# Optimization experiments

Measured on AMD Instinct MI355X. Metric: run time of the kernel, lower is better.

The kernel has to match this reference:

```python
"""Interleaved hybrid backbone for a flow-matching generator over latent tokens.

Layer i uses token mixer (i mod 2): 0 -> multi-scale pooling mixer (PoolFormer style),
1 -> multi-head latent attention (DeepSeek-V3 style, low-rank q/kv, decoupled 2-D axial
rotary key). Every layer is followed by a dense SwiGLU FFN. Every sub-layer uses sandwich
RMSNorm with adaLN shift/scale/gate from SiLU(c) (latent) or SiLU(c_ctx) (context).
Context tokens are an un-noised prefix through the same weights: they read only context,
while latent tokens read context + latent.

Inputs:  x (BATCH, SEQ, D_MODEL), c (BATCH, D_MODEL), ctx (BATCH, CTX_LEN, D_MODEL),
         c_ctx (D_MODEL,), plus per-layer parameters.
Output:  latent stream (BATCH, SEQ, D_MODEL).
"""
import jax, jax.numpy as jnp
from jax import lax

D_MODEL = 2048
BATCH = 2
SEQ = 8192
DEPTH = 4

GRID_W = 64
CTX_LEN = 256
N_MIXERS = 2
N_POOL_LAYERS = (DEPTH + 1) // 2
N_MLA_LAYERS = DEPTH // 2
POOL_WINDOWS = (2, 4, 8, 16)
POOL_GROUPS = len(POOL_WINDOWS)
POOL_GW = D_MODEL // POOL_GROUPS
N_HEADS = 16
Q_LORA = 512
KV_LORA = 512
QK_NOPE = 128
ROPE_DIM = 64
AXIS_DIM = ROPE_DIM // 2
V_DIM = 128
QK_DIM = QK_NOPE + ROPE_DIM
ATTN_SCALE = QK_DIM ** -0.5
ROPE_BASE = 10000.0
Q_BLOCK = 128
D_FF = ((8 * D_MODEL // 3 + 255) // 256) * 256
RMS_EPS = 1e-6
N_MOD = 6


def rmsnorm(x, g):
    xf = x.astype(jnp.float32)
    xf = xf * lax.rsqrt(jnp.mean(xf * xf, axis=-1, keepdims=True) + RMS_EPS)
    return (xf * g.astype(jnp.float32)).astype(x.dtype)


def modulate(h, shift, scale):
    return h * (1.0 + scale) + shift


def swiglu(u, w1, w3, w2):
    return (jax.nn.silu(u @ w1) * (u @ w3)) @ w2


def axial_rope_tables(L):
    """cos/sin of shape (L, 2, AXIS_DIM//2): axis 0 = row angles, axis 1 = column angles."""
    rows = L // GRID_W
    row = jnp.repeat(jnp.arange(rows, dtype=jnp.float32), GRID_W)
    col = jnp.tile(jnp.arange(GRID_W, dtype=jnp.float32), rows)
    inv = ROPE_BASE ** (-jnp.arange(0, AXIS_DIM, 2, dtype=jnp.float32) / AXIS_DIM)
    ang = jnp.stack([row[:, None] * inv, col[:, None] * inv], axis=1)
    return jnp.cos(ang), jnp.sin(ang)


def apply_axial_rope(x, cos, sin):
    """x: (B, L, [H,] ROPE_DIM); first half of dims rotated by row, second by column."""
    extra = x.ndim - 3
    half = AXIS_DIM // 2
    xs = x.reshape(x.shape[:-1] + (2, 2, half))
    bshape = (cos.shape[0],) + (1,) * extra + (2, half)
    c = cos.reshape(bshape).astype(x.dtype)
    s = sin.reshape(bshape).astype(x.dtype)
    x1, x2 = xs[..., 0, :], xs[..., 1, :]
    out = jnp.stack([x1 * c - x2 * s, x2 * c + x1 * s], axis=-2)
    return out.reshape(x.shape)


def pool_mixer(u, w, scale):
    """Multi-scale centred mean pooling minus identity, per-group linear map, channel scale.
    u: (B, L, D); w: (G, GW, GW); scale: (D,)."""
    B, L, D = u.shape
    t = jnp.arange(L)
    uf = u.astype(jnp.float32)
    csum = jnp.concatenate([jnp.zeros((B, 1, D), jnp.float32), lax.cumsum(uf, axis=1)], axis=1)
    outs = []
    for g, win in enumerate(POOL_WINDOWS):
        lo = jnp.clip(t - win // 2, 0, L)
        hi = jnp.clip(t + win // 2, 0, L)
        cs_g = csum[..., g * POOL_GW:(g + 1) * POOL_GW]
        cnt = (hi - lo).astype(jnp.float32)[None, :, None]
        outs.append((cs_g[:, hi] - cs_g[:, lo]) / cnt - uf[..., g * POOL_GW:(g + 1) * POOL_GW])
    pooled = jnp.stack(outs, axis=2).astype(u.dtype)
    y = jnp.einsum('blgc,gcd->blgd', pooled, w).reshape(B, L, D)
    return y * scale


def mla_queries(u, w_dq, q_norm, w_uq):
    B, L, _ = u.shape
    q = (rmsnorm(u @ w_dq, q_norm) @ w_uq).reshape(B, L, N_HEADS, QK_DIM)
    return q[..., :QK_NOPE], q[..., QK_NOPE:]


def mla_keys_values(u, w_dkv, kv_norm, w_ukv):
    B, L, _ = u.shape
    ckv = u @ w_dkv
    c_kv, k_rope = ckv[..., :KV_LORA], ckv[..., KV_LORA:]
    kv = (rmsnorm(c_kv, kv_norm) @ w_ukv).reshape(B, L, N_HEADS, QK_NOPE + V_DIM)
    return kv[..., :QK_NOPE], k_rope, kv[..., QK_NOPE:]


def attend(q_nope, q_rope, k_nope, k_rope, v):
    """q_*: (B, Q, H, .); k_nope, v: (B, K, H, .); k_rope shared over heads: (B, K, ROPE_DIM)."""
    s = jnp.einsum('bqhd,bkhd->bhqk', q_nope, k_nope) + jnp.einsum('bqhr,bkr->bhqk', q_rope, k_rope)
    p = jax.nn.softmax(s.astype(jnp.float32) * ATTN_SCALE, axis=-1).astype(v.dtype)
    return jnp.einsum('bhqk,bkhd->bqhd', p, v)


def blocked_attention(q_nope, q_rope, k_nope, k_rope, v):
    """Dense bidirectional attention swept over 128-query blocks."""
    B, L = q_nope.shape[:2]
    nb = L // Q_BLOCK

    def blocks(a):
        return jnp.moveaxis(a.reshape((B, nb, Q_BLOCK) + a.shape[2:]), 1, 0)

    out = lax.map(lambda qs: attend(qs[0], qs[1], k_nope, k_rope, v), (blocks(q_nope), blocks(q_rope)))
    return jnp.moveaxis(out, 0, 1).reshape(B, L, N_HEADS * V_DIM)


def mla_mixer(u, uc, cos, sin, w_dqkv, q_norm, w_uq, kv_norm, w_ukv, w_o, ctx_out):
    w_dq, w_dkv = w_dqkv[:, :Q_LORA], w_dqkv[:, Q_LORA:]
    qn, qr = mla_queries(u, w_dq, q_norm, w_uq)
    kn, kr, v = mla_keys_values(u, w_dkv, kv_norm, w_ukv)
    qr = apply_axial_rope(qr, cos, sin)
    kr = apply_axial_rope(kr, cos, sin)
    kn_c, kr_c, v_c = mla_keys_values(uc, w_dkv, kv_norm, w_ukv)
    k_nope = jnp.concatenate([kn_c, kn], axis=1)
    k_rope = jnp.concatenate([kr_c, kr], axis=1)
    vv = jnp.concatenate([v_c, v], axis=1)
    y = blocked_attention(qn, qr, k_nope, k_rope, vv) @ w_o
    yc = None
    if ctx_out:
        B, C = uc.shape[:2]
        qn_c, qr_c = mla_queries(uc, w_dq, q_norm, w_uq)
        yc = attend(qn_c, qr_c, kn_c, kr_c, v_c).reshape(B, C, N_HEADS * V_DIM) @ w_o
    return y, yc


def setup_inputs(seed: int = 0) -> dict:
    key = jax.random.key(seed)
    ks = jax.random.split(key, 18)
    D = D_MODEL

    def nrm(k, shape, scale):
        return jax.random.normal(k, shape, jnp.float32) * scale

    return {
        "x": nrm(ks[0], (BATCH, SEQ, D), 1.0),
        "c": nrm(ks[1], (BATCH, D), 1.0),
        "ctx": nrm(ks[2], (BATCH, CTX_LEN, D), 1.0),
        "c_ctx": nrm(ks[3], (D,), 1.0),
        "ada_w": nrm(ks[4], (DEPTH, D, N_MOD * D), 0.5 * D ** -0.5),
        "ada_b": nrm(ks[5], (DEPTH, N_MOD * D), 0.01),
        "norm_g": 1.0 + nrm(ks[6], (DEPTH, 4, D), 0.05),
        "pool_w": nrm(ks[7], (N_POOL_LAYERS, POOL_GROUPS, POOL_GW, POOL_GW), POOL_GW ** -0.5),
        "pool_scale": 1.0 + nrm(ks[8], (N_POOL_LAYERS, D), 0.1),
        "mla_w_dqkv": nrm(ks[9], (N_MLA_LAYERS, D, Q_LORA + KV_LORA + ROPE_DIM), D ** -0.5),
        "mla_q_norm": 1.0 + nrm(ks[10], (N_MLA_LAYERS, Q_LORA), 0.05),
        "mla_w_uq": nrm(ks[11], (N_MLA_LAYERS, Q_LORA, N_HEADS * QK_DIM), Q_LORA ** -0.5),
        "mla_kv_norm": 1.0 + nrm(ks[12], (N_MLA_LAYERS, KV_LORA), 0.05),
        "mla_w_ukv": nrm(ks[13], (N_MLA_LAYERS, KV_LORA, N_HEADS * (QK_NOPE + V_DIM)), KV_LORA ** -0.5),
        "mla_w_o": nrm(ks[14], (N_MLA_LAYERS, N_HEADS * V_DIM, D), (N_HEADS * V_DIM) ** -0.5),
        "ffn_w1": nrm(ks[15], (DEPTH, D, D_FF), D ** -0.5),
        "ffn_w3": nrm(ks[16], (DEPTH, D, D_FF), D ** -0.5),
        "ffn_w2": nrm(ks[17], (DEPTH, D_FF, D), D_FF ** -0.5),
    }


def reference(x, c, ctx, c_ctx, ada_w, ada_b, norm_g, pool_w, pool_scale, mla_w_dqkv, mla_q_norm,
              mla_w_uq, mla_kv_norm, mla_w_ukv, mla_w_o, ffn_w1, ffn_w3, ffn_w2):
    L = x.shape[1]
    cos, sin = axial_rope_tables(L)
    s_lat = jax.nn.silu(c)[:, None, :]
    s_ctx = jax.nn.silu(c_ctx)[None, None, :]
    h, hc = x, ctx
    for i in range(DEPTH):
        ctx_out = i < DEPTH - 1
        use_pool = i % N_MIXERS == 0
        j = i // N_MIXERS
        mod = jnp.split(s_lat @ ada_w[i] + ada_b[i], N_MOD, axis=-1)
        mod_c = jnp.split(s_ctx @ ada_w[i] + ada_b[i], N_MOD, axis=-1)
        u = modulate(rmsnorm(h, norm_g[i, 0]), mod[0], mod[1])
        if use_pool:
            y = pool_mixer(u, pool_w[j], pool_scale[j])
            if ctx_out:
                uc = modulate(rmsnorm(hc, norm_g[i, 0]), mod_c[0], mod_c[1])
                yc = pool_mixer(uc, pool_w[j], pool_scale[j])
        else:
            uc = modulate(rmsnorm(hc, norm_g[i, 0]), mod_c[0], mod_c[1])
            y, yc = mla_mixer(u, uc, cos, sin, mla_w_dqkv[j], mla_q_norm[j], mla_w_uq[j],
                              mla_kv_norm[j], mla_w_ukv[j], mla_w_o[j], ctx_out)
        h = h + mod[2] * rmsnorm(y, norm_g[i, 1])
        u = modulate(rmsnorm(h, norm_g[i, 2]), mod[3], mod[4])
        h = h + mod[5] * rmsnorm(swiglu(u, ffn_w1[i], ffn_w3[i], ffn_w2[i]), norm_g[i, 3])
        if ctx_out:
            hc = hc + mod_c[2] * rmsnorm(yc, norm_g[i, 1])
            uc = modulate(rmsnorm(hc, norm_g[i, 2]), mod_c[3], mod_c[4])
            hc = hc + mod_c[5] * rmsnorm(swiglu(uc, ffn_w1[i], ffn_w3[i], ffn_w2[i]), norm_g[i, 3])
    return h
```

## Files before the change

kernel.hip:

```cpp
#include <hip/hip_runtime.h>
#include <cstdio>
#include <cstdint>

#ifndef MK_PER_PHASE
#define MK_PER_PHASE 0
#endif

#ifndef PROBE_DBL
#define PROBE_DBL 0
#endif
#define LAS __attribute__((address_space(3)))
#define GAS __attribute__((address_space(1)))
typedef unsigned short bf16_t;
typedef short bf16x8 __attribute__((ext_vector_type(8)));
typedef short s16x4 __attribute__((ext_vector_type(4)));
typedef float f32x4 __attribute__((ext_vector_type(4)));
typedef float f32x2 __attribute__((ext_vector_type(2)));
typedef float f32x16 __attribute__((ext_vector_type(16)));
typedef unsigned u32x4 __attribute__((ext_vector_type(4)));
typedef unsigned u32x2 __attribute__((ext_vector_type(2)));

constexpr int D = 2048, SEQ = 8192, NB = 2, CTXL = 256, TL = NB * SEQ, TC = NB * CTXL, T = TL + TC;
constexpr int DFF = 5632, NH = 16, QKD = 192, NOPE = 128, ROPED = 64, VD = 128, QL = 512, KVL = 512;
constexpr int NDQKV = 1280;
// ... 346 lines not shown
        SLOAD(SO, KROW(j + SDEPTH)); SBAR();
        pv_d0(o, vb0, pa0, pa1, pa2, pa3); partialSM(pB0, pB1, m_reg, mnB, alB);
        __syncthreads(); SWAIT(); SWRITE(0, SE);
        RESC(alB); __syncthreads();
        SBAR(); qkt(pA0, pA1, K_lds, qr, r32, hi);
        finishSM(pB0, pB1, alB, l_reg, pa0, pa1, pa2, pa3); SBAR();
        if (SDEPTH == 1 || j + 3 < NT) SLOAD(SE, KROW(j + 1 + SDEPTH)); SBAR();
        pv_d0(o, vb0 + SHM_V, pa0, pa1, pa2, pa3); partialSM(pA0, pA1, m_reg, mnA, alA);
        __syncthreads(); SWAIT(); SWRITE(1, SO);
        RESC(alA); __syncthreads();
    }
    SBAR(); qkt(pB0, pB1, K_lds + SHM_K, qr, r32, hi);
    finishSM(pA0, pA1, alA, l_reg, pa0, pa1, pa2, pa3); SBAR();
    pv_d0(o, vb0, pa0, pa1, pa2, pa3); partialSM(pB0, pB1, m_reg, mnB, alB);
    __syncthreads(); RESC(alB);
    finishSM(pB0, pB1, alB, l_reg, pa0, pa1, pa2, pa3); SBAR();
    pv_d0(o, vb0 + SHM_V, pa0, pa1, pa2, pa3);
    if (hi == 0) li_l[r32] = l_reg; asm volatile("s_waitcnt lgkmcnt(0)" ::: "memory");
    float rli[16];
#pragma unroll
    for (int r = 0; r < 16; ++r) rli[r] = __builtin_amdgcn_rcpf(li_l[crow(r, hi)]);
    bf16_t* Ow = U.Ob + (size_t)(wid * QBLK) * D;
#pragma unroll
    for (int r = 0; r < 16; ++r) { const int orow = crow(r, hi);
#pragma unroll
        for (int d0 = 0; d0 < 4; ++d0) Ow[(size_t)orow * D + d0 * 32 + r32] = (bf16_t)(cvt_pk_bf16(o[d0][r] * rli[r], 0.f) & 0xffffu); }
    __syncthreads();
#undef KROW
#undef SLOAD
#undef SWRITE
#undef SWAIT
#undef RESC
}
}
constexpr size_t MiB = 1u << 20;
constexpr size_t WS_CTL = 0;
constexpr size_t WS_MOD = 64 * 1024;
constexpr size_t WS_SSQ = 1 * MiB;
constexpr size_t CTL_ZERO_BYTES = 3 * MiB;
constexpr size_t WS_ROPE = 3 * MiB;
constexpr size_t WS_W13 = 4 * MiB;
constexpr size_t WS_W2 = 180 * MiB;
constexpr size_t WS_WPOOL = 268 * MiB;
constexpr size_t WS_WDQKV = 272 * MiB;
constexpr size_t WS_WUP = 282 * MiB;
constexpr size_t WS_WO = 296 * MiB;
constexpr size_t WS_H = 312 * MiB;
constexpr size_t WS_U = 444 * MiB;
constexpr size_t WS_Y = 510 * MiB;
constexpr size_t WS_P = 576 * MiB;
constexpr size_t WS_G = 642 * MiB;
constexpr size_t WS_CQKV = 824 * MiB;
constexpr size_t WS_Q = 866 * MiB;
constexpr size_t WS_KV = 965 * MiB;
constexpr size_t WS_KR = 1097 * MiB;
constexpr size_t WS_YP = 1100 * MiB;
constexpr size_t WS_END = 1148 * MiB;
static_assert(WS_W13 + (size_t)4 * 11264 * 2048 * 2 <= WS_W2 && WS_W2 + (size_t)4 * 2048 * 5632 * 2 <= WS_WPOOL && WS_H + (size_t)T * D * 4 <= WS_U && WS_U + (size_t)T * D * 2 <= WS_Y, "ws map");
static_assert(WS_G + (size_t)T * DFF * 2 <= WS_CQKV && WS_CQKV + (size_t)T * NDQKV * 2 <= WS_Q && WS_Q + (size_t)T * NQ * 2 <= WS_KV && WS_KV + (size_t)T * NKV * 2 <= WS_KR && WS_KR + (size_t)T * ROPED * 2 <= WS_YP && WS_YP + (size_t)11 * TC * D * 4 <= WS_END, "ws map");
static_assert(WS_MOD + (size_t)4 * 3 * NMOD * 4 <= WS_SSQ && WS_SSQ + (size_t)16 * T * 4 <= CTL_ZERO_BYTES, "ctl map");
constexpr int CW_TMO = 0, CW_BAR = 4096;

constexpr int RING_BYTES = 131072, MISC_OFF = RING_BYTES, LDS_BYTES = 147456;
static_assert(att::LDS_BYTES <= RING_BYTES, "attention LDS");

#define XB_TMO      128
#define XB_XCNT(j)  (256  + 64 * (j))
#define XB_XSUB(j)  (1280 + 64 * (j))
#define XB_XGEN(j)  (2304 + 64 * (j))
#define XB_TOP      3328
#define XB_TOPGEN   3392
#define XCD_BAR_WORDS 3456
#define XB_SPIN_CAP (1u << 22)
__device__ __forceinline__ unsigned xb_ld(unsigned* p)              { return __hip_atomic_load(p, __ATOMIC_RELAXED, __HIP_MEMORY_SCOPE_AGENT); }
__device__ __forceinline__ unsigned xb_add(unsigned* p, unsigned v) { return __hip_atomic_fetch_add(p, v, __ATOMIC_RELAXED, __HIP_MEMORY_SCOPE_AGENT); }
__device__ __forceinline__ unsigned xb_xcc_id() { return (unsigned)__builtin_amdgcn_s_getreg((3 << 11) | 20) & 0xFu; }
#define XB_SPIN(cond, bar) do { unsigned _sp = 0; while (cond) { __builtin_amdgcn_s_sleep(1); \
    if ((++_sp & 255u) == 0u) { if (xb_ld(&(bar)[XB_TMO])) break; if (_sp > XB_SPIN_CAP) { atomicAdd(&(bar)[XB_TMO], 1u); break; } } } } while (0)
struct XcdBarrier { unsigned* bar; unsigned x; volatile LAS unsigned* st; };
__device__ __forceinline__ XcdBarrier xcd_barrier_post(unsigned* bar, volatile LAS unsigned* st) {
    XcdBarrier b; b.bar = bar; b.x = xb_xcc_id(); b.st = st;
    if (threadIdx.x == 0) (void)xb_add(&bar[XB_XCNT(b.x)], 1u);
    return b;
}
__device__ __forceinline__ void xcd_barrier_complete(unsigned* bar, unsigned x, unsigned& nloc, unsigned& nx) {
    const unsigned G = gridDim.x * gridDim.y * gridDim.z;
    unsigned sum, cnt, mine, sp = 0u;
    for (;;) {
        sum = 0u; cnt = 0u; mine = 0u;
#pragma unroll
        for (unsigned j = 0; j < 16; ++j) { const unsigned c = xb_ld(&bar[XB_XCNT(j)]); sum += c; cnt += (c > 0u) ? 1u : 0u; mine = (j == x) ? c : mine; }
        if (sum == G) break;
        __builtin_amdgcn_s_sleep(1);
        if ((++sp & 255u) == 0u) { if (xb_ld(&bar[XB_TMO])) break; if (sp > XB_SPIN_CAP) { atomicAdd(&bar[XB_TMO], 1u); break; } }
    }
    nloc = mine > 0u ? mine : 1u; nx = cnt > 0u ? cnt : 1u;
}
__device__ __forceinline__ void xcd_barrier(const XcdBarrier& b) {
    asm volatile("s_waitcnt vmcnt(0)" ::: "memory");
    __syncthreads();
    if (threadIdx.x == 0) {
        unsigned* bar = b.bar;
        __builtin_amdgcn_s_waitcnt(0);
        unsigned nloc = b.st[0], nx = b.st[1];
        if (nloc == 0u) { xcd_barrier_complete(bar, b.x, nloc, nx); b.st[0] = nloc; b.st[1] = nx; }
        const unsigned old = xb_add(&bar[XB_XSUB(b.x)], 1u);
        const unsigned gen = old / nloc;
        if (old + 1u == (gen + 1u) * nloc) {
            __builtin_amdgcn_fence(__ATOMIC_RELEASE, "agent");
            asm volatile("s_waitcnt vmcnt(0)" ::: "memory");
            const unsigned og = xb_add(&bar[XB_TOP], 1u);
            const unsigned tg = og / nx;
            if (og + 1u == (tg + 1u) * nx) xb_add(&bar[XB_TOPGEN], 1u);
            else XB_SPIN(xb_ld(&bar[XB_TOPGEN]) == tg, bar);
            __builtin_amdgcn_fence(__ATOMIC_ACQUIRE, "agent");
            xb_add(&bar[XB_XGEN(b.x)], 1u);
            asm volatile("s_waitcnt vmcnt(0)" ::: "memory");
        } else {
            XB_SPIN(xb_ld(&bar[XB_XGEN(b.x)]) == gen, bar);
            __builtin_amdgcn_fence(__ATOMIC_ACQUIRE, "agent");
            asm volatile("s_waitcnt vmcnt(0)" ::: "memory");
        }
    }
    __syncthreads();
}

#define LDS_WAIT() asm volatile("s_waitcnt lgkmcnt(0)" ::: "memory")
__device__ __forceinline__ void tr_item(const float* __restrict__ W, int ldw, int k0, int n0, bf16_t* __restrict__ WT, int ldt, int drow0, const float* __restrict__ ksc, const float* __restrict__ nsc, LAS float* scr, int lane) {
    const float ns = nsc ? nsc[n0 + (lane & 31)] : 1.f;
#pragma unroll 8
    for (int i = 0; i < 32; ++i) { const int kk = 2 * i + (lane >> 5); float v = W[(size_t)(k0 + kk) * ldw + n0 + (lane & 31)] * ns; if (ksc) v *= ksc[k0 + kk]; scr[kk * 33 + (lane & 31)] = v; }
    LDS_WAIT(); asm volatile("" ::: "memory");
    const int c = lane & 7;
#pragma unroll
    for (int j = 0; j < 4; ++j) { const int n = (lane >> 3) + 8 * j; const LAS float* s = scr + (8 * c) * 33 + n;
        u32x4 o; o.x = cvt_pk_bf16(s[0 * 33], s[1 * 33]); o.y = cvt_pk_bf16(s[2 * 33], s[3 * 33]); o.z = cvt_pk_bf16(s[4 * 33], s[5 * 33]); o.w = cvt_pk_bf16(s[6 * 33], s[7 * 33]);
        *(u32x4*)(WT + (size_t)(drow0 + n) * ldt + k0 + 8 * c) = o; }
    LDS_WAIT(); asm volatile("" ::: "memory");
}

struct In {
    const float *x, *c, *ctx, *c_ctx, *ada_w, *ada_b, *norm_g, *pool_w, *pool_scale, *w_dqkv, *q_norm, *w_uq, *kv_norm, *w_ukv, *w_o, *w1, *w3, *w2;
};

__device__ __forceinline__ void prologue(const In& I, unsigned char* ws, LAS unsigned char* lds, int gw, int ngw, int wave, int lane, int gtid, int ngt) {
    LAS float* scr = (LAS float*)(lds + wave * 16384);
    bf16_t* W13 = (bf16_t*)(ws + WS_W13); bf16_t* W2 = (bf16_t*)(ws + WS_W2); bf16_t* WPOOL = (bf16_t*)(ws + WS_WPOOL); bf16_t* WDQKV = (bf16_t*)(ws + WS_WDQKV);
    bf16_t* WUP = (bf16_t*)(ws + WS_WUP); bf16_t* WO = (bf16_t*)(ws + WS_WO);
    constexpr int I_F = (D / 64) * (DFF / 32);
    constexpr int I_P = (512 / 64) * (512 / 32);
    constexpr int I_DQ = (D / 64) * (1088 / 32);
    constexpr int I_UQ = (QL / 64) * (NQ / 32), I_UKV = (KVL / 64) * (NKV / 32);
    constexpr int I_O = (D / 64) * (D / 32);
    constexpr int N_FFN = 12 * I_F, N_POOL = 8 * I_P, N_DQ = 2 * I_DQ, N_UQ = 2 * I_UQ, N_UKV = 2 * I_UKV, N_O = 2 * I_O;
    constexpr int NITEMS = N_FFN + N_POOL + N_DQ + N_UQ + N_UKV + N_O;
#if PROBE_DBL == 1
    for (int rep = 0; rep < 2; ++rep)
#endif
    for (int it = gw; it < NITEMS; it += ngw) {
        int r = it;
        if (r < N_FFN) { const int l = r / (3 * I_F), q = r % (3 * I_F), which = q / I_F, item = q % I_F;
            if (which < 2) { const int nblk = DFF / 32, kb = item / nblk, nb = item % nblk, n0 = nb * 32;
                tr_item((which ? I.w3 : I.w1) + (size_t)l * D * DFF, DFF, kb * 64, n0, W13 + (size_t)l * 2 * DFF * D, D, 256 * (n0 >> 7) + 128 * which + (n0 & 127), nullptr, nullptr, scr, lane); }
            else { const int nblk = D / 32, kb = item / nblk, nb = item % nblk;
                tr_item(I.w2 + (size_t)l * DFF * D, D, kb * 64, nb * 32, W2 + (size_t)l * D * DFF, DFF, nb * 32, nullptr, nullptr, scr, lane); }
            continue; }
        r -= N_FFN;
        if (r < N_POOL) { const int jg = r / I_P, item = r % I_P, j = jg >> 2, g = jg & 3, nblk = 512 / 32, kb = item / nblk, nb = item % nblk;
            tr_item(I.pool_w + (size_t)jg * 512 * 512, 512, kb * 64, nb * 32, WPOOL + (size_t)j * D * 512, 512, g * 512 + nb * 32, nullptr, I.pool_scale + j * D + g * 512, scr, lane); continue; }
        r -= N_POOL;
        if (r < N_DQ) { const int j = r / I_DQ, item = r % I_DQ, nblk = 1088 / 32, kb = item / nblk, nb = item % nblk;
            tr_item(I.w_dqkv + (size_t)j * D * 1088, 1088, kb * 64, nb * 32, WDQKV + (size_t)j * NDQKV * D, D, nb * 32, nullptr, nullptr, scr, lane); continue; }
        r -= N_DQ;
        if (r < N_UQ) { const int j = r / I_UQ, item = r % I_UQ, nblk = NQ / 32, kb = item / nblk, nb = item % nblk;
            tr_item(I.w_uq + (size_t)j * QL * NQ, NQ, kb * 64, nb * 32, WUP + (size_t)j * NUP * 512, 512, nb * 32, I.q_norm + j * QL, nullptr, scr, lane); continue; }
        r -= N_UQ;
        if (r < N_UKV) { const int j = r / I_UKV, item = r % I_UKV, nblk = NKV / 32, kb = item / nblk, nb = item % nblk;
            tr_item(I.w_ukv + (size_t)j * KVL * NKV, NKV, kb * 64, nb * 32, WUP + (size_t)j * NUP * 512, 512, NQ + nb * 32, I.kv_norm + j * KVL, nullptr, scr, lane); continue; }
        r -= N_UKV;
        { const int j = r / I_O, item = r % I_O, nblk = D / 32, kb = item / nblk, nb = item % nblk;
            tr_item(I.w_o + (size_t)j * D * D, D, kb * 64, nb * 32, WO + (size_t)j * D * D, D, nb * 32, nullptr, nullptr, scr, lane); }
    }
    { constexpr int PER = (NDQKV - 1088) * D / 8;
        for (int i = gtid; i < 2 * PER; i += ngt) { const int j = i / PER, q = i % PER; *(u32x4*)(WDQKV + (size_t)j * NDQKV * D + (size_t)1088 * D + (size_t)q * 8) = (u32x4){0u, 0u, 0u, 0u}; } }
    if (gtid < 128 * 16) { const int pos = gtid >> 4, f = gtid & 15; const float inv = powf(10000.f, -(float)(2 * f) / 32.f), ang = (float)pos * inv;
        float* tab = (float*)(ws + WS_ROPE); tab[gtid * 2] = cosf(ang); tab[gtid * 2 + 1] = sinf(ang); }
    { float* MOD = (float*)(ws + WS_MOD); constexpr int NSTRIP = NMOD / 256, KSPL = 16, KLEN = D / KSPL;
        for (int task = gw; task < 4 * NSTRIP * KSPL; task += ngw) { const int ks = task % KSPL, st = (task / KSPL) % NSTRIP, l = task / (KSPL * NSTRIP), k0 = ks * KLEN;
            float sv[3][2];
#pragma unroll
            for (int h = 0; h < 2; ++h) { const int k = k0 + h * 64 + lane; const float c0 = I.c[k], c1 = I.c[D + k], c2 = I.c_ctx[k];
                sv[0][h] = c0 / (1.f + __expf(-c0)); sv[1][h] = c1 / (1.f + __expf(-c1)); sv[2][h] = c2 / (1.f + __expf(-c2)); }
            const float* wp = I.ada_w + ((size_t)l * D + k0) * NMOD + st * 256 + lane * 4;
            f32x4 a0 = {0.f, 0.f, 0.f, 0.f}, a1 = a0, a2 = a0;
#pragma unroll
            for (int h = 0; h < 2; ++h)
#pragma unroll 8
                for (int kk = 0; kk < 64; ++kk) { const f32x4 w = *(const f32x4*)(wp + (size_t)(h * 64 + kk) * NMOD);
                    a0 += w * __shfl(sv[0][h], kk); a1 += w * __shfl(sv[1][h], kk); a2 += w * __shfl(sv[2][h], kk); }
            if (ks == 0) { const f32x4 bv = *(const f32x4*)(I.ada_b + (size_t)l * NMOD + st * 256 + lane * 4); a0 += bv; a1 += bv; a2 += bv; }
            float* mp = MOD + (size_t)l * 3 * NMOD + st * 256 + lane * 4;
#pragma unroll
            for (int e = 0; e < 4; ++e) { unsafeAtomicAdd(mp + e, a0[e]); unsafeAtomicAdd(mp + NMOD + e, a1[e]); unsafeAtomicAdd(mp + 2 * NMOD + e, a2[e]); }
        } }
}

struct RN { const float* hin_lat; const float* hin_ctx; const bf16_t* Y; const float* Yp; int nparts; const float* gate; const float* gY; float* hout_lat; float* hout_ctx;
            const float* gN; const float* shift; const float* scale; bf16_t* U; int nrows; };
template <bool HAS_Y, bool WRITE_U>
__device__ __forceinline__ void resid_norm(const RN& a, LAS unsigned char* lds, int gw, int ngw, int tid) {
    asm volatile("" : "+v"(tid)); const int lane = tid & 63;
    typedef const GAS char* gcp; typedef GAS char* gp;
    for (int i = tid; i < 3 * (D / 4); i += NTHREADS) { const int s = i / (D / 4), c4 = i % (D / 4); LAS f32x4* t = (LAS f32x4*)(lds + s * 24576) + c4;
        if (HAS_Y) t[0] = *(const GAS f32x4*)((gcp)(a.gate + (size_t)s * NMOD) + 16 * c4) * *(const GAS f32x4*)((gcp)a.gY + 16 * c4);
        if (WRITE_U) { t[D / 4] = *(const GAS f32x4*)((gcp)a.gN + 16 * c4) * (*(const GAS f32x4*)((gcp)(a.scale + (size_t)s * NMOD) + 16 * c4) + 1.f); t[2 * (D / 4)] = *(const GAS f32x4*)((gcp)(a.shift + (size_t)s * NMOD) + 16 * c4); } }
    __syncthreads();
    const unsigned l16 = (unsigned)lane * 16u, l8 = (unsigned)lane * 8u;
    const int nrows = a.nrows, nparts = a.nparts;
#define LDF4(base, j) (*(const GAS f32x4*)((gcp)(base) + l16 + 1024u * (j)))
#define RN_LOAD(h, yw, r) do { const float* hp_ = (r) < TL ? a.hin_lat + (size_t)(r) * D : a.hin_ctx + (size_t)((r) - TL) * D; \
// ... 81 lines not shown
#endif
#ifndef EN_S3
#define EN_S3 1
#endif
#ifndef EN_S4
#define EN_S4 1
#endif
#ifndef EN_S5
#define EN_S5 1
#endif
#ifndef EN_S6
#define EN_S6 1
#endif
#ifndef EN_S7
#define EN_S7 1
#endif
struct Args { const float* in[18]; float* out; unsigned char* ws; int ph_lo, ph_hi; };
constexpr int N_PHASES = 34;
constexpr int SPLIT_POOL = 2, SPLIT_WO = 8, SPLIT_FFN2 = 11;

__global__ void __launch_bounds__(NTHREADS, 2) mk_fwd(Args args) {
    extern __shared__ __attribute__((aligned(16))) unsigned char lds_raw[];
    LAS unsigned char* lds = (LAS unsigned char*)lds_raw;
    volatile LAS unsigned* MISC = (volatile LAS unsigned*)(lds + MISC_OFF);
    const int G = gridDim.x, bid = blockIdx.x, ngw = G * NWAVES, ngt = G * NTHREADS;
    unsigned char* ws = args.ws;
    for (int u = threadIdx.x; u < (LDS_BYTES - MISC_OFF) / 4; u += NTHREADS) ((LAS unsigned*)(lds + MISC_OFF))[u] = 0u;
    __syncthreads();
    const int lo = args.ph_lo, hi = args.ph_hi;
    const bool use_bar = (hi - lo) > 1;
    XcdBarrier bar; bar.bar = (unsigned*)(ws + WS_CTL) + CW_BAR; bar.x = 0; bar.st = MISC + 8;
    if (use_bar) bar = xcd_barrier_post((unsigned*)(ws + WS_CTL) + CW_BAR, MISC + 8);
#define IN(k) (lo <= (k) && (k) < hi)
#define PHASE_END(k) do { if (hi > (k) + 1) xcd_barrier(bar); } while (0)
#define SITE() int tid = threadIdx.x; asm volatile("" : "+v"(tid)); const int lane = tid & 63, wave = __builtin_amdgcn_readfirstlane(tid >> 6), gw = bid * NWAVES + wave, gtid = bid * NTHREADS + tid; \
               (void)lane; (void)gw; (void)gtid; const __attribute__((address_space(4))) char* kp_ = (const __attribute__((address_space(4))) char*)__builtin_amdgcn_kernarg_segment_ptr(); asm volatile("" : "+s"(kp_)); \
               unsigned char* wsl = *(unsigned char* const __attribute__((address_space(4)))*)(kp_ + 19 * 8); asm volatile("" : "+s"(wsl))
#define KIN(k) (*(const float* const __attribute__((address_space(4)))*)(kp_ + (k) * 8))
#define KOUT() (*(float* const __attribute__((address_space(4)))*)(kp_ + 18 * 8))
#define WP(type, off) ((type*)(wsl + (off)))

    if (EN_P0 && IN(0)) { SITE();
        In I; I.x = KIN(0); I.c = KIN(1); I.ctx = KIN(2); I.c_ctx = KIN(3); I.ada_w = KIN(4); I.ada_b = KIN(5); I.norm_g = KIN(6); I.pool_w = KIN(7);
        I.pool_scale = KIN(8); I.w_dqkv = KIN(9); I.q_norm = KIN(10); I.w_uq = KIN(11); I.kv_norm = KIN(12); I.w_ukv = KIN(13); I.w_o = KIN(14); I.w1 = KIN(15); I.w3 = KIN(16); I.w2 = KIN(17);
        prologue(I, wsl, lds, gw, ngw, wave, lane, gtid, ngt); PHASE_END(0); }
    if (EN_P1 && IN(1)) { SITE(); const float* MOD = WP(const float, WS_MOD);
        RN a; a.hin_lat = KIN(0); a.hin_ctx = KIN(2); a.Y = nullptr; a.Yp = nullptr; a.nparts = 0; a.gate = nullptr; a.gY = nullptr; a.hout_lat = nullptr; a.hout_ctx = nullptr;
        a.gN = KIN(6); a.shift = MOD; a.scale = MOD + D; a.U = WP(bf16_t, WS_U); a.nrows = T;
        resid_norm<false, true>(a, lds, gw, ngw, tid); PHASE_END(1); }

    for (int L = 0; L < 4; ++L) {
        const int base = 2 + 8 * L, j = L >> 1; const bool pool = (L & 1) == 0;
        const int Mrows = (L == 3) ? TL : T;
        if (EN_S0 && IN(base + 0)) { SITE();
            if (pool) pool_phase(WP(const bf16_t, WS_U), WP(bf16_t, WS_P), bid, G, tid);
            else { float* SSQ = WP(float, WS_SSQ);
                pg8::Gemm g{WP(const bf16_t, WS_U), WP(const bf16_t, WS_WDQKV) + (size_t)j * NDQKV * D, T, NDQKV, D, D, D}; pg8::StaticOrder S; S.init(T, NDQKV, D, G, bid);
                pg8::EpiStore E{WP(bf16_t, WS_CQKV), NDQKV, SSQ + (size_t)(4 * L + 2) * T, SSQ + (size_t)(4 * L + 3) * T, 2, 4, 0, 0};
                pg8::gemm_phase<pg8::EpiStore, pg8::StaticOrder>(lds, g, S, E); }
            PHASE_END(base + 0); }
        if (EN_S1 && !pool && IN(base + 1)) { SITE(); float* SSQ = WP(float, WS_SSQ);
            krope_phase(WP(const bf16_t, WS_CQKV), WP(bf16_t, WS_KR), WP(const float, WS_ROPE), gtid, ngt);
            pg8::Gemm g{WP(const bf16_t, WS_CQKV), WP(const bf16_t, WS_WUP) + (size_t)j * NUP * 512, T, NUP, 512, NDQKV, 512}; pg8::StaticOrder S; S.init(T, NUP, 512, G, bid);
            pg8::EpiUp E{WP(bf16_t, WS_Q), WP(bf16_t, WS_KV), SSQ + (size_t)(4 * L + 2) * T, SSQ + (size_t)(4 * L + 3) * T};
            pg8::gemm_phase<pg8::EpiUp, pg8::StaticOrder>(lds, g, S, E);
            PHASE_END(base + 1); }
        if (EN_S2 && !pool && IN(base + 2)) { SITE();
            const bf16_t* Qb = WP(const bf16_t, WS_Q); const bf16_t* KV = WP(const bf16_t, WS_KV); bf16_t* P = WP(bf16_t, WS_P);
            const int nlat = NB * NH * (SEQ / 256), nunits = nlat + (L == 1 ? NB * NH : 0);
            for (int u = bid; u < nunits; u += G) {
                att::Unit A;
                if (u < nlat) { const int pair = (u >> 8) * 8 + (u & 7), qb = (u & 255) >> 3, b = pair >> 4, h = pair & 15; const int row0 = b * SEQ + qb * 256;
                    A.Qb = Qb + (size_t)row0 * NQ + h * QKD; A.KVh = KV + h * 256; A.Ob = P + (size_t)row0 * D + h * VD; A.kb_lat = b * SEQ; A.nt_lat = SEQ / 64; A.kb_ctx = TL + b * CTXL; A.NT = SEQ / 64 + CTXL / 64; A.qpos0 = qb * 256; }
                else { const int v = u - nlat, b = v >> 4, h = v & 15; const int row0 = TL + b * CTXL;
                    A.Qb = Qb + (size_t)row0 * NQ + h * QKD; A.KVh = KV + h * 256; A.Ob = P + (size_t)row0 * D + h * VD; A.kb_lat = 0; A.nt_lat = 0; A.kb_ctx = row0; A.NT = CTXL / 64; A.qpos0 = -1; }
                att::attn_unit(A, WP(const bf16_t, WS_KR), WP(const float, WS_ROPE), (char*)lds_raw);
            }
            PHASE_END(base + 2); }
        if (EN_S3 && IN(base + 3)) { SITE();
            pg8::Gemm g; pg8::EpiY E{WP(bf16_t, WS_Y), WP(float, WS_YP), D, TL, TC, 0, 0}; pg8::HybridOrder S;
            if (pool) { g = pg8::Gemm{WP(const bf16_t, WS_P), WP(const bf16_t, WS_WPOOL) + (size_t)j * D * 512, Mrows, D, 512, D, 512}; E.a_grp_tiles = 2; E.a_grp_off = 512; S.init(TL, Mrows, D, 512, G, bid, SPLIT_POOL); }
            else { g = pg8::Gemm{WP(const bf16_t, WS_P), WP(const bf16_t, WS_WO) + (size_t)j * D * D, Mrows, D, D, D, D}; S.init(TL, Mrows, D, D, G, bid, SPLIT_WO); }
            pg8::gemm_phase<pg8::EpiY, pg8::HybridOrder>(lds, g, S, E);
            PHASE_END(base + 3); }
        if (EN_S4 && IN(base + 4)) { SITE(); const float* modL = WP(const float, WS_MOD) + (size_t)L * 3 * NMOD; const float* gL = KIN(6) + (size_t)L * 4 * D; float* H = WP(float, WS_H);
            RN a; a.hin_lat = L == 0 ? KIN(0) : H; a.hin_ctx = L == 0 ? KIN(2) : H + (size_t)TL * D; a.Y = WP(const bf16_t, WS_Y); a.Yp = WP(const float, WS_YP); a.nparts = Mrows > TL ? (pool ? SPLIT_POOL : SPLIT_WO) : 0; a.gate = modL + 2 * D; a.gY = gL + D;
            a.hout_lat = H; a.hout_ctx = H + (size_t)TL * D; a.gN = gL + 2 * D; a.shift = modL + 3 * D; a.scale = modL + 4 * D; a.U = WP(bf16_t, WS_U); a.nrows = Mrows;
#if PROBE_DBL == 4
            { RN b = a; b.hout_lat = WP(float, WS_G); b.hout_ctx = WP(float, WS_G) + (size_t)TL * D; b.U = WP(bf16_t, WS_Q); resid_norm<true, true>(b, lds, gw, ngw, tid); }
#endif
            resid_norm<true, true>(a, lds, gw, ngw, tid); PHASE_END(base + 4); }
        if (EN_S5 && IN(base + 5)) { SITE(); pg8::Gemm g{WP(const bf16_t, WS_U), WP(const bf16_t, WS_W13) + (size_t)L * 2 * DFF * D, Mrows, 2 * DFF, D, D, D}; pg8::StaticOrder S; S.init(Mrows, 2 * DFF, D, G, bid);
            pg8::EpiSwiGLU E{WP(bf16_t, WS_G), DFF};
            pg8::gemm_phase<pg8::EpiSwiGLU, pg8::StaticOrder>(lds, g, S, E);
#if PROBE_DBL == 5
            __syncthreads(); pg8::gemm_phase<pg8::EpiSwiGLU, pg8::StaticOrder>(lds, g, S, E);
#endif
            PHASE_END(base + 5); }
        if (EN_S6 && IN(base + 6)) { SITE();
            pg8::Gemm g{WP(const bf16_t, WS_G), WP(const bf16_t, WS_W2) + (size_t)L * D * DFF, Mrows, D, DFF, DFF, DFF}; pg8::HybridOrder S; S.init(TL, Mrows, D, DFF, G, bid, SPLIT_FFN2);
            pg8::EpiY E{WP(bf16_t, WS_Y), WP(float, WS_YP), D, TL, TC, 0, 0};
            pg8::gemm_phase<pg8::EpiY, pg8::HybridOrder>(lds, g, S, E);
#if PROBE_DBL == 6
            __syncthreads(); pg8::gemm_phase<pg8::EpiY, pg8::HybridOrder>(lds, g, S, E);
#endif
            PHASE_END(base + 6); }
        if (EN_S7 && IN(base + 7)) { SITE(); const float* modL = WP(const float, WS_MOD) + (size_t)L * 3 * NMOD; const float* gL = KIN(6) + (size_t)L * 4 * D; float* H = WP(float, WS_H);
            RN a; a.hin_lat = H; a.hin_ctx = H + (size_t)TL * D; a.Y = WP(const bf16_t, WS_Y); a.Yp = WP(const float, WS_YP); a.nparts = L < 3 ? SPLIT_FFN2 : 0; a.gate = modL + 5 * D; a.gY = gL + 3 * D;
            if (L < 3) { a.hout_lat = H; a.hout_ctx = H + (size_t)TL * D; a.gN = gL + 4 * D; a.shift = modL + 3 * NMOD; a.scale = modL + 3 * NMOD + D; a.U = WP(bf16_t, WS_U); a.nrows = T;
#if PROBE_DBL == 4
                { RN b = a; b.hout_lat = WP(float, WS_G); b.hout_ctx = WP(float, WS_G) + (size_t)TL * D; b.U = WP(bf16_t, WS_Q); resid_norm<true, true>(b, lds, gw, ngw, tid); }
#endif
                resid_norm<true, true>(a, lds, gw, ngw, tid); }
            else { a.hout_lat = KOUT(); a.hout_ctx = nullptr; a.gN = nullptr; a.shift = nullptr; a.scale = nullptr; a.U = nullptr; a.nrows = TL;
                resid_norm<true, false>(a, lds, gw, ngw, tid); }
            PHASE_END(base + 7); }
    }
#undef IN
#undef PHASE_END
}

extern "C" void kernel_launch(void* const* d_in, const int* in_sizes, int n_in, void* d_out, int out_size, void* d_ws, size_t ws_size, hipStream_t stream) {
    static int grid = 0;
    if (grid == 0) {
        if (n_in != 18 || in_sizes[0] != TL * D || out_size != TL * D || ws_size < WS_END) { fprintf(stderr, "kernel_launch: unexpected shapes (n_in %d, in0 %d, out %d, ws %zu); nothing launched\n", n_in, n_in > 0 ? in_sizes[0] : -1, out_size, ws_size); grid = -1; return; }
        int dev = 0, cus = 0, per_cu = 0;
        if (hipGetDevice(&dev) != hipSuccess || hipDeviceGetAttribute(&cus, hipDeviceAttributeMultiprocessorCount, dev) != hipSuccess) { grid = -1; return; }
        if (hipFuncSetAttribute((const void*)mk_fwd, hipFuncAttributeMaxDynamicSharedMemorySize, LDS_BYTES) != hipSuccess) { fprintf(stderr, "kernel_launch: hipFuncSetAttribute failed\n"); grid = -1; return; }
        if (hipOccupancyMaxActiveBlocksPerMultiprocessor(&per_cu, (const void*)mk_fwd, NTHREADS, LDS_BYTES) != hipSuccess || per_cu < 1) { fprintf(stderr, "kernel_launch: occupancy query says %d blocks per CU\n", per_cu); }
        (void)hipGetLastError();
// ... 17 lines not shown
```

Measured before the change: 8.753 ms.

## Add triple-buffered DMA attention unit and batch weight-transpose loads

After: 8.631 ms. Within noise of the previous version (-1.4%).

```diff
diff --git a/kernel.hip b/kernel.hip
--- a/kernel.hip
+++ b/kernel.hip
@@ -402,6 +402,88 @@
 #undef SWAIT
 #undef RESC
 }
+
+constexpr int SLOT = 40960, KR_OFF = 16384, V_OFF = 24576, LDS2_BYTES = 3 * SLOT + NWAVES * 64 * 4;
+__device__ __forceinline__ void qkt2(f32x16& p0, f32x16& p1, LAS const char* lds, int kn, int kr, const bf16x8* qr) {
+    p0 = f32x16{}; p1 = f32x16{};
+#pragma unroll
+    for (int d0 = 0; d0 < 8; ++d0) { const int a = kn ^ (d0 << 5);
+        const bf16x8 b0 = *reinterpret_cast<LAS const bf16x8*>(lds + a), b1 = *reinterpret_cast<LAS const bf16x8*>(lds + a + 32 * 256);
+        p0 = __builtin_amdgcn_mfma_f32_32x32x16_bf16(b0, qr[d0], p0, 0, 0, 0); p1 = __builtin_amdgcn_mfma_f32_32x32x16_bf16(b1, qr[d0], p1, 0, 0, 0); }
+#pragma unroll
+    for (int d0 = 0; d0 < 4; ++d0) { const int a = kr ^ (d0 << 5);
+        const bf16x8 b0 = *reinterpret_cast<LAS const bf16x8*>(lds + a), b1 = *reinterpret_cast<LAS const bf16x8*>(lds + a + 32 * 128);
+        p0 = __builtin_amdgcn_mfma_f32_32x32x16_bf16(b0, qr[8 + d0], p0, 0, 0, 0); p1 = __builtin_amdgcn_mfma_f32_32x32x16_bf16(b1, qr[8 + d0], p1, 0, 0, 0); }
+}
+__device__ __forceinline__ void attn_unit2(const Unit& U, const bf16_t* __restrict__ KR, const float* __restrict__ ropetab, LAS unsigned char* lds) {
+    int tid = threadIdx.x; asm volatile("" : "+v"(tid));
+    const int wid = __builtin_amdgcn_readfirstlane(tid >> 6), lane = tid & 63, r32 = lane & 31, hi = lane >> 5;
+    LAS float* wsf = (LAS float*)(lds + 3 * SLOT) + wid * 64; LAS float* li_l = wsf; LAS float* al_l = wsf + 32;
+    float m_reg = -1e30f, l_reg = 0; f32x16 o[4] = {}; bf16x8 qr[12];
+    const bf16_t* Qw = U.Qb + (size_t)(wid * QBLK + r32) * NQ + hi * 8;
+#pragma unroll
+    for (int d0 = 0; d0 < 12; ++d0) qr[d0] = *reinterpret_cast<const bf16x8*>(Qw + d0 * 16);
+    if (U.qpos0 >= 0) { const int t = U.qpos0 + wid * QBLK + r32, pr = t >> 6, pc = t & 63;
+        rope8(qr[8], qr[9], ropetab + (pr * 16 + hi * 8) * 2); rope8(qr[10], qr[11], ropetab + (pc * 16 + hi * 8) * 2); }
+    unsigned von[2], vov[2], vor;
+#pragma unroll
+    for (int i = 0; i < 2; ++i) { const int p = (wid * 2 + i) * 64 + lane;
+        { const int row = p >> 4, c = (p & 15) ^ (row & 15); von[i] = (unsigned)(row * (NKV * 2) + c * 16); }
+        { const int sub = p >> 5, within = p & 31, kk = (sub >> 2) * 8 + (within >> 2), k = (kk & ~0xC) | ((kk & 4) << 1) | ((kk & 8) >> 1), c = (sub & 3) * 32 + (within & 3) * 8; vov[i] = (unsigned)(k * (NKV * 2) + NOPE * 2 + c * 2); } }
+    { const int p = wid * 64 + lane, row = p >> 3, c = (p & 7) ^ ((row >> 1) & 7); vor = (unsigned)(row * (ROPED * 2) + c * 16); }
+    const int kn0 = r32 * 256 + ((hi ^ (r32 & 15)) << 4), kr0 = KR_OFF + r32 * 128 + ((hi ^ ((r32 >> 1) & 7)) << 4), vb0 = (int)(uintptr_t)lds + V_OFF + v_rd_base(lane);
+    const int nt_lat = U.nt_lat, kb_lat = U.kb_lat, kb_ctx = U.kb_ctx - 64 * nt_lat, NT = U.NT;
+    const bf16_t* KVh = U.KVh;
+    const unsigned ldsw2 = (unsigned)wid * 2048u, ldsw1 = (unsigned)wid * 1024u;
+#define KROW(j) (((j) < nt_lat ? kb_lat : kb_ctx) + 64 * (j))
+#define DMA(j, so) do { const size_t _k = (size_t)KROW(j); const char* _kv = (const char*)KVh + _k * (NKV * 2); const char* _kr = (const char*)KR + _k * (ROPED * 2); \
+    __builtin_amdgcn_global_load_lds((const unsigned*)(_kv + von[0]), (LAS unsigned*)(lds + (so) + ldsw2), 16, 0, 0); \
+    __builtin_amdgcn_global_load_lds((const unsigned*)(_kv + von[1]), (LAS unsigned*)(lds + (so) + ldsw2 + 1024), 16, 0, 0); \
+    __builtin_amdgcn_global_load_lds((const unsigned*)(_kr + vor), (LAS unsigned*)(lds + (so) + KR_OFF + ldsw1), 16, 0, 0); \
+    __builtin_amdgcn_global_load_lds((const unsigned*)(_kv + vov[0]), (LAS unsigned*)(lds + (so) + V_OFF + ldsw2), 16, 0, 0); \
+    __builtin_amdgcn_global_load_lds((const unsigned*)(_kv + vov[1]), (LAS unsigned*)(lds + (so) + V_OFF + ldsw2 + 1024), 16, 0, 0); } while (0)
+#define TILE_BAR() asm volatile("s_waitcnt vmcnt(0) lgkmcnt(0)\n\ts_barrier" ::: "memory")
+#define RESC2(a) do { if (__any((a) < 1.f)) { if (hi == 0) al_l[r32] = (a); asm volatile("s_waitcnt lgkmcnt(0)" ::: "memory"); \
+    _Pragma("unroll") for (int d = 0; d < 4; ++d) _Pragma("unroll") for (int r = 0; r < 16; ++r) o[d][r] *= al_l[crow(r, hi)]; } } while (0)
+    f32x16 pA0, pA1, pB0, pB1; float mnA, mnB, alA, alB; bf16x8 pa0, pa1, pa2, pa3;
+    int s_prev = 0, s_cur = SLOT, s_next = 2 * SLOT;
+    DMA(0, 0); DMA(1, SLOT); TILE_BAR();
+    qkt2(pA0, pA1, (LAS const char*)lds, kn0, kr0, qr); partialSM(pA0, pA1, m_reg, mnA, alA);
+    for (int j = 1; j + 1 < NT; j += 2) {
+        DMA(j + 1, s_next); SBAR();
+        qkt2(pB0, pB1, (LAS const char*)lds, kn0 + s_cur, kr0 + s_cur, qr);
+        finishSM(pA0, pA1, alA, l_reg, pa0, pa1, pa2, pa3); SBAR();
+        pv_d0(o, vb0 + s_prev, pa0, pa1, pa2, pa3); partialSM(pB0, pB1, m_reg, mnB, alB);
+        RESC2(alB); TILE_BAR();
+        { const int t = s_prev; s_prev = s_cur; s_cur = s_next; s_next = t; }
+        if (j + 2 < NT) DMA(j + 2, s_next); SBAR();
+        qkt2(pA0, pA1, (LAS const char*)lds, kn0 + s_cur, kr0 + s_cur, qr);
+        finishSM(pB0, pB1, alB, l_reg, pa0, pa1, pa2, pa3); SBAR();
+        pv_d0(o, vb0 + s_prev, pa0, pa1, pa2, pa3); partialSM(pA0, pA1, m_reg, mnA, alA);
+        RESC2(alA); TILE_BAR();
+        { const int t = s_prev; s_prev = s_cur; s_cur = s_next; s_next = t; }
+    }
+    SBAR(); qkt2(pB0, pB1, (LAS const char*)lds, kn0 + s_cur, kr0 + s_cur, qr);
+    finishSM(pA0, pA1, alA, l_reg, pa0, pa1, pa2, pa3); SBAR();
+    pv_d0(o, vb0 + s_prev, pa0, pa1, pa2, pa3); partialSM(pB0, pB1, m_reg, mnB, alB);
+    RESC2(alB);
+    finishSM(pB0, pB1, alB, l_reg, pa0, pa1, pa2, pa3); SBAR();
+    pv_d0(o, vb0 + s_cur, pa0, pa1, pa2, pa3);
+    if (hi == 0) li_l[r32] = l_reg; asm volatile("s_waitcnt lgkmcnt(0)" ::: "memory");
+    float rli[16];
+#pragma unroll
+    for (int r = 0; r < 16; ++r) rli[r] = __builtin_amdgcn_rcpf(li_l[crow(r, hi)]);
+    bf16_t* Ow = U.Ob + (size_t)(wid * QBLK) * D;
+#pragma unroll
+    for (int r = 0; r < 16; ++r) { const int orow = crow(r, hi);
+#pragma unroll
+        for (int d0 = 0; d0 < 4; ++d0) Ow[(size_t)orow * D + d0 * 32 + r32] = (bf16_t)(cvt_pk_bf16(o[d0][r] * rli[r], 0.f) & 0xffffu); }
+    TILE_BAR();
+#undef KROW
+#undef DMA
+#undef TILE_BAR
+#undef RESC2
+}
 }
 constexpr size_t MiB = 1u << 20;
 constexpr size_t WS_CTL = 0;
@@ -432,7 +514,7 @@
 constexpr int CW_TMO = 0, CW_BAR = 4096;
 
 constexpr int RING_BYTES = 131072, MISC_OFF = RING_BYTES, LDS_BYTES = 147456;
-static_assert(att::LDS_BYTES <= RING_BYTES, "attention LDS");
+static_assert(att::LDS_BYTES <= RING_BYTES && att::LDS2_BYTES <= RING_BYTES, "attention LDS");
 
 #define XB_TMO      128
 #define XB_XCNT(j)  (256  + 64 * (j))
@@ -498,8 +580,15 @@
 #define LDS_WAIT() asm volatile("s_waitcnt lgkmcnt(0)" ::: "memory")
 __device__ __forceinline__ void tr_item(const float* __restrict__ W, int ldw, int k0, int n0, bf16_t* __restrict__ WT, int ldt, int drow0, const float* __restrict__ ksc, const float* __restrict__ nsc, LAS float* scr, int lane) {
     const float ns = nsc ? nsc[n0 + (lane & 31)] : 1.f;
-#pragma unroll 8
-    for (int i = 0; i < 32; ++i) { const int kk = 2 * i + (lane >> 5); float v = W[(size_t)(k0 + kk) * ldw + n0 + (lane & 31)] * ns; if (ksc) v *= ksc[k0 + kk]; scr[kk * 33 + (lane & 31)] = v; }
+    float v[32];
+    const float* wp = W + (size_t)(k0 + (lane >> 5)) * ldw + n0 + (lane & 31);
+#pragma unroll
+    for (int i = 0; i < 32; ++i) v[i] = wp[(size_t)(2 * i) * ldw];
+    if (ksc) {
+#pragma unroll
+        for (int i = 0; i < 32; ++i) v[i] *= ksc[k0 + 2 * i + (lane >> 5)]; }
+#pragma unroll
+    for (int i = 0; i < 32; ++i) scr[(2 * i + (lane >> 5)) * 33 + (lane & 31)] = v[i] * ns;
     LDS_WAIT(); asm volatile("" ::: "memory");
     const int c = lane & 7;
 #pragma unroll
@@ -509,6 +598,15 @@
     LDS_WAIT(); asm volatile("" ::: "memory");
 }
 
+constexpr int I_F = (D / 64) * (DFF / 32);
+__device__ __forceinline__ void ffn_item(const float* w1, const float* w3, const float* w2, bf16_t* W13, bf16_t* W2, int l, int q, LAS float* scr, int lane) {
+    const int which = q / I_F, item = q % I_F;
+    if (which < 2) { const int nblk = DFF / 32, kb = item / nblk, nb = item % nblk, n0 = nb * 32;
+        tr_item((which ? w3 : w1) + (size_t)l * D * DFF, DFF, kb * 64, n0, W13 + (size_t)l * 2 * DFF * D, D, 256 * (n0 >> 7) + 128 * which + (n0 & 127), nullptr, nullptr, scr, lane); }
+    else { const int nblk = D / 32, kb = item / nblk, nb = item % nblk;
+        tr_item(w2 + (size_t)l * DFF * D, D, kb * 64, nb * 32, W2 + (size_t)l * D * DFF, DFF, nb * 32, nullptr, nullptr, scr, lane); }
+}
+
 struct In {
     const float *x, *c, *ctx, *c_ctx, *ada_w, *ada_b, *norm_g, *pool_w, *pool_scale, *w_dqkv, *q_norm, *w_uq, *kv_norm, *w_ukv, *w_o, *w1, *w3, *w2;
 };
@@ -517,24 +615,15 @@
     LAS float* scr = (LAS float*)(lds + wave * 16384);
     bf16_t* W13 = (bf16_t*)(ws + WS_W13); bf16_t* W2 = (bf16_t*)(ws + WS_W2); bf16_t* WPOOL = (bf16_t*)(ws + WS_WPOOL); bf16_t* WDQKV = (bf16_t*)(ws + WS_WDQKV);
     bf16_t* WUP = (bf16_t*)(ws + WS_WUP); bf16_t* WO = (bf16_t*)(ws + WS_WO);
-    constexpr int I_F = (D / 64) * (DFF / 32);
     constexpr int I_P = (512 / 64) * (512 / 32);
     constexpr int I_DQ = (D / 64) * (1088 / 32);
     constexpr int I_UQ = (QL / 64) * (NQ / 32), I_UKV = (KVL / 64) * (NKV / 32);
     constexpr int I_O = (D / 64) * (D / 32);
     constexpr int N_FFN = 12 * I_F, N_POOL = 8 * I_P, N_DQ = 2 * I_DQ, N_UQ = 2 * I_UQ, N_UKV = 2 * I_UKV, N_O = 2 * I_O;
     constexpr int NITEMS = N_FFN + N_POOL + N_DQ + N_UQ + N_UKV + N_O;
-#if PROBE_DBL == 1
-    for (int rep = 0; rep < 2; ++rep)
-#endif
     for (int it = gw; it < NITEMS; it += ngw) {
         int r = it;
-        if (r < N_FFN) { const int l = r / (3 * I_F), q = r % (3 * I_F), which = q / I_F, item = q % I_F;
-            if (which < 2) { const int nblk = DFF / 32, kb = item / nblk, nb = item % nblk, n0 = nb * 32;
-                tr_item((which ? I.w3 : I.w1) + (size_t)l * D * DFF, DFF, kb * 64, n0, W13 + (size_t)l * 2 * DFF * D, D, 256 * (n0 >> 7) + 128 * which + (n0 & 127), nullptr, nullptr, scr, lane); }
-            else { const int nblk = D / 32, kb = item / nblk, nb = item % nblk;
-                tr_item(I.w2 + (size_t)l * DFF * D, D, kb * 64, nb * 32, W2 + (size_t)l * D * DFF, DFF, nb * 32, nullptr, nullptr, scr, lane); }
-            continue; }
+        if (r < N_FFN) { ffn_item(I.w1, I.w3, I.w2, W13, W2, r / (3 * I_F), r % (3 * I_F), scr, lane); continue; }
         r -= N_FFN;
         if (r < N_POOL) { const int jg = r / I_P, item = r % I_P, j = jg >> 2, g = jg & 3, nblk = 512 / 32, kb = item / nblk, nb = item % nblk;
             tr_item(I.pool_w + (size_t)jg * 512 * 512, 512, kb * 64, nb * 32, WPOOL + (size_t)j * D * 512, 512, g * 512 + nb * 32, nullptr, I.pool_scale + j * D + g * 512, scr, lane); continue; }
@@ -555,7 +644,12 @@
         for (int i = gtid; i < 2 * PER; i += ngt) { const int j = i / PER, q = i % PER; *(u32x4*)(WDQKV + (size_t)j * NDQKV * D + (size_t)1088 * D + (size_t)q * 8) = (u32x4){0u, 0u, 0u, 0u}; } }
     if (gtid < 128 * 16) { const int pos = gtid >> 4, f = gtid & 15; const float inv = powf(10000.f, -(float)(2 * f) / 32.f), ang = (float)pos * inv;
         float* tab = (float*)(ws + WS_ROPE); tab[gtid * 2] = cosf(ang); tab[gtid * 2 + 1] = sinf(ang); }
-    { float* MOD = (float*)(ws + WS_MOD); constexpr int NSTRIP = NMOD / 256, KSPL = 16, KLEN = D / KSPL;
+#if PROBE_DBL == 10
+    for (int rep = 0; rep < 2; ++rep)
+#else
+    constexpr int rep = 1;
+#endif
+    { float* MOD = (float*)(ws + (rep ? WS_MOD : WS_YP)); constexpr int NSTRIP = NMOD / 256, KSPL = 16, KLEN = D / KSPL;
         for (int task = gw; task < 4 * NSTRIP * KSPL; task += ngw) { const int ks = task % KSPL, st = (task / KSPL) % NSTRIP, l = task / (KSPL * NSTRIP), k0 = ks * KLEN;
             float sv[3][2];
 #pragma unroll
@@ -703,7 +797,11 @@
     XcdBarrier bar; bar.bar = (unsigned*)(ws + WS_CTL) + CW_BAR; bar.x = 0; bar.st = MISC + 8;
     if (use_bar) bar = xcd_barrier_post((unsigned*)(ws + WS_CTL) + CW_BAR, MISC + 8);
 #define IN(k) (lo <= (k) && (k) < hi)
+#if PROBE_DBL == 9
+#define PHASE_END(k) do { if (hi > (k) + 1) { xcd_barrier(bar); xcd_barrier(bar); } } while (0)
+#else
 #define PHASE_END(k) do { if (hi > (k) + 1) xcd_barrier(bar); } while (0)
+#endif
 #define SITE() int tid = threadIdx.x; asm volatile("" : "+v"(tid)); const int lane = tid & 63, wave = __builtin_amdgcn_readfirstlane(tid >> 6), gw = bid * NWAVES + wave, gtid = bid * NTHREADS + tid; \
                (void)lane; (void)gw; (void)gtid; const __attribute__((address_space(4))) char* kp_ = (const __attribute__((address_space(4))) char*)__builtin_amdgcn_kernarg_segment_ptr(); asm volatile("" : "+s"(kp_)); \
                unsigned char* wsl = *(unsigned char* const __attribute__((address_space(4)))*)(kp_ + 19 * 8); asm volatile("" : "+s"(wsl))
@@ -724,17 +822,28 @@
         const int base = 2 + 8 * L, j = L >> 1; const bool pool = (L & 1) == 0;
         const int Mrows = (L == 3) ? TL : T;
         if (EN_S0 && IN(base + 0)) { SITE();
-            if (pool) pool_phase(WP(const bf16_t, WS_U), WP(bf16_t, WS_P), bid, G, tid);
+            if (pool) { pool_phase(WP(const bf16_t, WS_U), WP(bf16_t, WS_P), bid, G, tid);
+#if PROBE_DBL == 2
+                pool_phase(WP(const bf16_t, WS_U), WP(bf16_t, WS_P), bid, G, tid);
+#endif
+            }
             else { float* SSQ = WP(float, WS_SSQ);
                 pg8::Gemm g{WP(const bf16_t, WS_U), WP(const bf16_t, WS_WDQKV) + (size_t)j * NDQKV * D, T, NDQKV, D, D, D}; pg8::StaticOrder S; S.init(T, NDQKV, D, G, bid);
                 pg8::EpiStore E{WP(bf16_t, WS_CQKV), NDQKV, SSQ + (size_t)(4 * L + 2) * T, SSQ + (size_t)(4 * L + 3) * T, 2, 4, 0, 0};
-                pg8::gemm_phase<pg8::EpiStore, pg8::StaticOrder>(lds, g, S, E); }
+                pg8::gemm_phase<pg8::EpiStore, pg8::StaticOrder>(lds, g, S, E);
+#if PROBE_DBL == 8
+                __syncthreads(); E.ssq0 = WP(float, WS_YP); E.ssq1 = WP(float, WS_YP) + T; pg8::gemm_phase<pg8::EpiStore, pg8::StaticOrder>(lds, g, S, E);
+#endif
+                }
             PHASE_END(base + 0); }
         if (EN_S1 && !pool && IN(base + 1)) { SITE(); float* SSQ = WP(float, WS_SSQ);
             krope_phase(WP(const bf16_t, WS_CQKV), WP(bf16_t, WS_KR), WP(const float, WS_ROPE), gtid, ngt);
             pg8::Gemm g{WP(const bf16_t, WS_CQKV), WP(const bf16_t, WS_WUP) + (size_t)j * NUP * 512, T, NUP, 512, NDQKV, 512}; pg8::StaticOrder S; S.init(T, NUP, 512, G, bid);
             pg8::EpiUp E{WP(bf16_t, WS_Q), WP(bf16_t, WS_KV), SSQ + (size_t)(4 * L + 2) * T, SSQ + (size_t)(4 * L + 3) * T};
             pg8::gemm_phase<pg8::EpiUp, pg8::StaticOrder>(lds, g, S, E);
+#if PROBE_DBL == 3
+            __syncthreads(); pg8::gemm_phase<pg8::EpiUp, pg8::StaticOrder>(lds, g, S, E);
+#endif
             PHASE_END(base + 1); }
         if (EN_S2 && !pool && IN(base + 2)) { SITE();
             const bf16_t* Qb = WP(const bf16_t, WS_Q); const bf16_t* KV = WP(const bf16_t, WS_KV); bf16_t* P = WP(bf16_t, WS_P);
@@ -745,7 +854,7 @@
                     A.Qb = Qb + (size_t)row0 * NQ + h * QKD; A.KVh = KV + h * 256; A.Ob = P + (size_t)row0 * D + h * VD; A.kb_lat = b * SEQ; A.nt_lat = SEQ / 64; A.kb_ctx = TL + b * CTXL; A.NT = SEQ / 64 + CTXL / 64; A.qpos0 = qb * 256; }
                 else { const int v = u - nlat, b = v >> 4, h = v & 15; const int row0 = TL + b * CTXL;
                     A.Qb = Qb + (size_t)row0 * NQ + h * QKD; A.KVh = KV + h * 256; A.Ob = P + (size_t)row0 * D + h * VD; A.kb_lat = 0; A.nt_lat = 0; A.kb_ctx = row0; A.NT = CTXL / 64; A.qpos0 = -1; }
-                att::attn_unit(A, WP(const bf16_t, WS_KR), WP(const float, WS_ROPE), (char*)lds_raw);
+                att::attn_unit2(A, WP(const bf16_t, WS_KR), WP(const float, WS_ROPE), lds);
             }
             PHASE_END(base + 2); }
         if (EN_S3 && IN(base + 3)) { SITE();
@@ -753,6 +862,9 @@
             if (pool) { g = pg8::Gemm{WP(const bf16_t, WS_P), WP(const bf16_t, WS_WPOOL) + (size_t)j * D * 512, Mrows, D, 512, D, 512}; E.a_grp_tiles = 2; E.a_grp_off = 512; S.init(TL, Mrows, D, 512, G, bid, SPLIT_POOL); }
             else { g = pg8::Gemm{WP(const bf16_t, WS_P), WP(const bf16_t, WS_WO) + (size_t)j * D * D, Mrows, D, D, D, D}; S.init(TL, Mrows, D, D, G, bid, SPLIT_WO); }
             pg8::gemm_phase<pg8::EpiY, pg8::HybridOrder>(lds, g, S, E);
+#if PROBE_DBL == 7
+            __syncthreads(); pg8::gemm_phase<pg8::EpiY, pg8::HybridOrder>(lds, g, S, E);
+#endif
             PHASE_END(base + 3); }
         if (EN_S4 && IN(base + 4)) { SITE(); const float* modL = WP(const float, WS_MOD) + (size_t)L * 3 * NMOD; const float* gL = KIN(6) + (size_t)L * 4 * D; float* H = WP(float, WS_H);
             RN a; a.hin_lat = L == 0 ? KIN(0) : H; a.hin_ctx = L == 0 ? KIN(2) : H + (size_t)TL * D; a.Y = WP(const bf16_t, WS_Y); a.Yp = WP(const float, WS_YP); a.nparts = Mrows > TL ? (pool ? SPLIT_POOL : SPLIT_WO) : 0; a.gate = modL + 2 * D; a.gY = gL + D;
@@ -764,9 +876,6 @@
         if (EN_S5 && IN(base + 5)) { SITE(); pg8::Gemm g{WP(const bf16_t, WS_U), WP(const bf16_t, WS_W13) + (size_t)L * 2 * DFF * D, Mrows, 2 * DFF, D, D, D}; pg8::StaticOrder S; S.init(Mrows, 2 * DFF, D, G, bid);
             pg8::EpiSwiGLU E{WP(bf16_t, WS_G), DFF};
             pg8::gemm_phase<pg8::EpiSwiGLU, pg8::StaticOrder>(lds, g, S, E);
-#if PROBE_DBL == 5
-            __syncthreads(); pg8::gemm_phase<pg8::EpiSwiGLU, pg8::StaticOrder>(lds, g, S, E);
-#endif
             PHASE_END(base + 5); }
         if (EN_S6 && IN(base + 6)) { SITE();
             pg8::Gemm g{WP(const bf16_t, WS_G), WP(const bf16_t, WS_W2) + (size_t)L * D * DFF, Mrows, D, DFF, DFF, DFF}; pg8::HybridOrder S; S.init(TL, Mrows, D, DFF, G, bid, SPLIT_FFN2);
```
